# Performance work log

Measured on AMD Instinct MI355X. Metric: run time of the kernel, lower is better.

Reference implementation:

```python
import jax, jax.numpy as jnp
from jax import lax
import numpy as np

D_MODEL = 1024
BATCH = 2
SEQ = 8192
DEPTH = 4

POOL_WINDOWS = (2, 4, 8, 16)
POOL_GROUPS = 4
POOL_W = D_MODEL // 2
POOL_GC = POOL_W // POOL_GROUPS
HEAD_DIM = 64
B_HEADS = 8
B_W = B_HEADS * HEAD_DIM
IDX_HEADS = 8
IDX_DIM = 32
DSA_TOPK = 256
C_HEADS = 8
C_KV_GROUPS = 2
C_W = C_HEADS * HEAD_DIM
KVW = C_KV_GROUPS * HEAD_DIM
CMP_LEN = 32
CMP_STRIDE = 16
SLC_LEN = 64
SLC_N = 16
WIN = 512
FORCE_BONUS = 1e4
N_BRANCH = 3
QBLK = 128
LN_EPS = 1e-5
NEG = -1e30
ALPHA = (2 * DEPTH) ** 0.25
BETA = (8 * DEPTH) ** -0.25

IN_WIDTHS = (POOL_W, POOL_W,
             B_W, HEAD_DIM, HEAD_DIM, B_W,
             IDX_HEADS * IDX_DIM, IDX_DIM, IDX_HEADS,
             C_W, KVW, KVW, KVW, KVW, KVW, KVW,
             C_HEADS * 3, C_W,
             N_BRANCH * D_MODEL)
N_IN = sum(IN_WIDTHS)


def _layernorm(x, g, b):
    xf = x.astype(jnp.float32)
    mu = jnp.mean(xf, axis=-1, keepdims=True)
    var = jnp.mean(jnp.square(xf - mu), axis=-1, keepdims=True)
    return ((xf - mu) * lax.rsqrt(var + LN_EPS) * g + b).astype(x.dtype)


def _masked_softmax(s, mask):
    p = jax.nn.softmax(jnp.where(mask, s.astype(jnp.float32), NEG), axis=-1)
    return p * mask


def _pool_mixer(xa, w, b, scale):
    B_, S, _ = xa.shape
    xg = xa.reshape(B_, S, POOL_GROUPS, POOL_GC)
    c = jnp.pad(jnp.cumsum(xg.astype(jnp.float32), axis=1), ((0, 0), (1, 0), (0, 0), (0, 0)))
    pos = jnp.arange(1, S + 1, dtype=jnp.float32)
    outs = []
    for g, wnd in enumerate(POOL_WINDOWS):
        cg = c[:, :, g]
        lo = jnp.pad(cg[:, :S + 1 - wnd], ((0, 0), (wnd - 1, 0), (0, 0)))
        mean = (cg[:, 1:] - lo) / jnp.minimum(pos, float(wnd))[None, :, None]
        outs.append(mean - xg[:, :, g].astype(jnp.float32))
    pooled = jnp.stack(outs, axis=2).astype(xa.dtype)
    y = jnp.einsum('bsgc,gcd->bsgd', pooled, w) + b
    return y.reshape(B_, S, POOL_W) * scale


def _dsa_mixer(q, k, v, iq, ik, iw):
    B_, S = q.shape[:2]
    topk = min(DSA_TOPK, S // 4)
    nb = S // QBLK
    key_pos = jnp.arange(S)
    gather = jax.vmap(lambda kk, ii: kk[ii])

    def block(i):
        q0 = i * QBLK
        t = q0 + jnp.arange(QBLK)
        qb = lax.dynamic_slice_in_dim(q, q0, QBLK, axis=1)
        iqb = lax.dynamic_slice_in_dim(iq, q0, QBLK, axis=1)
        iwb = lax.dynamic_slice_in_dim(iw, q0, QBLK, axis=1)
        rel = jax.nn.relu(jnp.einsum('bthd,bsd->bths', iqb, ik))
        score = jnp.einsum('bths,bth->bts', rel, iwb).astype(jnp.float32)
        causal = key_pos[None, :] <= t[:, None]
        score = jnp.where(causal[None], score, NEG)
        _, idx = lax.top_k(score, topk)
        kg = gather(k, idx)
        vg = gather(v, idx)
        s = jnp.einsum('bthd,btkd->bthk', qb, kg) * (HEAD_DIM ** -0.5)
        valid = (idx <= t[None, :, None])[:, :, None, :]
        p = _masked_softmax(s, valid).astype(v.dtype)
        return jnp.einsum('bthk,btkd->bthd', p, vg)

    o = lax.map(block, jnp.arange(nb))
    return o.transpose(1, 0, 2, 3, 4).reshape(B_, S, B_W)


def _nsa_mixer(q, kc_tok, vc_tok, ks, vs, kw, vw, gates, pos_k, pos_v, w1k, w2k, w1v, w2v):
    B_, S = q.shape[:2]
    G, R, dh = C_KV_GROUPS, C_HEADS // C_KV_GROUPS, HEAD_DIM
    nb = S // QBLK
    n_c = (S - CMP_LEN) // CMP_STRIDE + 1
    n_s = S // SLC_LEN
    n_sel = min(SLC_N, n_s)
    nk_sel = n_sel * SLC_LEN
    c_start = jnp.arange(n_c) * CMP_STRIDE
    blk_idx = c_start[:, None] + jnp.arange(CMP_LEN)[None, :]

    def compress(tok, pos, w1, w2):
        blk = tok[:, blk_idx] + pos[:, None, :]
        blk = blk.transpose(0, 1, 3, 2, 4).reshape(B_, n_c, G, CMP_LEN * dh)
        h = jax.nn.silu(jnp.einsum('bngf,fe->bnge', blk, w1))
        return jnp.einsum('bnge,ef->bngf', h, w2)

    kcmp = compress(kc_tok, pos_k, w1k, w2k)
    vcmp = compress(vc_tok, pos_v, w1v, w2v)
    cmp_end = c_start + CMP_LEN - 1
    s_start = jnp.arange(n_s) * SLC_LEN
    overlap = ((c_start[:, None] <= s_start[None, :] + SLC_LEN - 1)
               & (cmp_end[:, None] >= s_start[None, :])).astype(jnp.float32)
    ksT = ks.transpose(0, 2, 1, 3)
    vsT = vs.transpose(0, 2, 1, 3)
    kw_pad = jnp.pad(kw, ((0, 0), (WIN, 0), (0, 0), (0, 0)))
    vw_pad = jnp.pad(vw, ((0, 0), (WIN, 0), (0, 0), (0, 0)))
    gather2 = jax.vmap(jax.vmap(lambda kk, ii: kk[ii]))
    sel_j = jnp.arange(n_s)
    scale = HEAD_DIM ** -0.5

    def block(i):
        q0 = i * QBLK
        t = q0 + jnp.arange(QBLK)
        qb = lax.dynamic_slice_in_dim(q, q0, QBLK, axis=1).reshape(B_, QBLK, G, R, dh) * scale
        s_c = jnp.einsum('btgrd,bngd->btgrn', qb, kcmp)
        m_c = (cmp_end[None, :] <= t[:, None])[None, :, None, None, :]
        p_c = _masked_softmax(s_c, m_c)
        o_c = jnp.einsum('btgrn,bngd->btgrd', p_c.astype(vcmp.dtype), vcmp)
        imp = jnp.einsum('btgrn,ns->btgs', p_c, overlap)
        blk_t = t // SLC_LEN
        forced = (sel_j[None, :] == 0) | (sel_j[None, :] == blk_t[:, None]) | (sel_j[None, :] == blk_t[:, None] - 1)
        admissible = s_start[None, :] <= t[:, None]
        imp = imp + jnp.where(forced, FORCE_BONUS, 0.0)[None, :, None, :]
        imp = jnp.where(admissible[None, :, None, :], imp, NEG)
        _, sel = lax.top_k(imp, n_sel)
        tok = (sel[..., None] * SLC_LEN + jnp.arange(SLC_LEN)).reshape(B_, QBLK, G, nk_sel)
        tokT = tok.transpose(0, 2, 1, 3).reshape(B_, G, QBLK * nk_sel)
        kg = gather2(ksT, tokT).reshape(B_, G, QBLK, nk_sel, dh)
        vg = gather2(vsT, tokT).reshape(B_, G, QBLK, nk_sel, dh)
        s_s = jnp.einsum('btgrd,bgtkd->btgrk', qb, kg)
        m_s = (tok <= t[None, :, None, None])[:, :, :, None, :]
        p_s = _masked_softmax(s_s, m_s).astype(vg.dtype)
        o_s = jnp.einsum('btgrk,bgtkd->btgrd', p_s, vg)
        kwb = lax.dynamic_slice_in_dim(kw_pad, q0, QBLK + WIN, axis=1)
        vwb = lax.dynamic_slice_in_dim(vw_pad, q0, QBLK + WIN, axis=1)
        kpos = q0 - WIN + jnp.arange(QBLK + WIN)
        m_w = (kpos[None, :] >= 0) & (kpos[None, :] <= t[:, None]) & (kpos[None, :] > t[:, None] - WIN)
        s_w = jnp.einsum('btgrd,bkgd->btgrk', qb, kwb)
        p_w = _masked_softmax(s_w, m_w[None, :, None, None, :]).astype(vwb.dtype)
        o_w = jnp.einsum('btgrk,bkgd->btgrd', p_w, vwb)
        gb = jax.nn.sigmoid(lax.dynamic_slice_in_dim(gates, q0, QBLK, axis=1)).reshape(B_, QBLK, G, R, 3)
        o = gb[..., 0:1] * o_c + gb[..., 1:2] * o_s + gb[..., 2:3] * o_w
        return o.reshape(B_, QBLK, C_W)

    o = lax.map(block, jnp.arange(nb))
    return o.transpose(1, 0, 2, 3).reshape(B_, S, C_W)


def _layer(x, w_in, b_in, pool_w, pool_b, pool_scale, pos_k, pos_v, w1k, w2k, w1v, w2v,
           w_pa, w_pb, w_pc, w_o, ln_g, ln_b):
    B_, S, _ = x.shape
    u = jnp.einsum('bsd,de->bse', x, w_in) + b_in
    points = [int(p) for p in np.cumsum(IN_WIDTHS)[:-1]]
    (a_x, a_z, b_q, b_k, b_v, b_z, i_q, i_k, i_w, c_q, c_kc, c_vc, c_ks, c_vs,
     c_kw, c_vw, c_g, c_z, g_merge) = jnp.split(u, points, axis=-1)
    y_a = _pool_mixer(a_x, pool_w, pool_b, pool_scale) * jax.nn.silu(a_z)
    y_b = _dsa_mixer(b_q.reshape(B_, S, B_HEADS, HEAD_DIM), b_k, b_v,
                     i_q.reshape(B_, S, IDX_HEADS, IDX_DIM), i_k,
                     i_w * (IDX_HEADS ** -0.5 * IDX_DIM ** -0.5)) * jax.nn.silu(b_z)
    kv = lambda t_: t_.reshape(B_, S, C_KV_GROUPS, HEAD_DIM)
    y_c = _nsa_mixer(c_q.reshape(B_, S, C_HEADS, HEAD_DIM), kv(c_kc), kv(c_vc), kv(c_ks), kv(c_vs),
                     kv(c_kw), kv(c_vw), c_g.reshape(B_, S, C_HEADS, 3),
                     pos_k, pos_v, w1k, w2k, w1v, w2v) * jax.nn.silu(c_z)
    g = jax.nn.sigmoid(g_merge).reshape(B_, S, N_BRANCH, D_MODEL)
    m = (g[:, :, 0] * jnp.einsum('bse,ed->bsd', y_a, w_pa)
         + g[:, :, 1] * jnp.einsum('bse,ed->bsd', y_b, w_pb)
         + g[:, :, 2] * jnp.einsum('bse,ed->bsd', y_c, w_pc))
    out = jnp.einsum('bsd,de->bse', m, w_o)
    return _layernorm(ALPHA * x + out, ln_g, ln_b)


def setup_inputs(seed: int = 0) -> dict:
    key = jax.random.key(seed)
    ks = jax.random.split(key, 19)
    nrm = lambda k, shape, s: jax.random.normal(k, shape, jnp.float32) * s
    L, D = DEPTH, D_MODEL
    return {
        "x": nrm(ks[0], (BATCH, SEQ, D), 1.0),
        "w_in": nrm(ks[1], (L, D, N_IN), D ** -0.5),
        "b_in": nrm(ks[2], (L, N_IN), 0.02),
        "pool_w": nrm(ks[3], (L, POOL_GROUPS, POOL_GC, POOL_GC), POOL_GC ** -0.5),
        "pool_b": nrm(ks[4], (L, POOL_GROUPS, POOL_GC), 0.02),
        "pool_scale": 1.0 + nrm(ks[5], (L, POOL_W), 0.02),
        "cmp_pos_k": nrm(ks[6], (L, CMP_LEN, HEAD_DIM), 0.1),
        "cmp_pos_v": nrm(ks[7], (L, CMP_LEN, HEAD_DIM), 0.1),
        "cmp_w1_k": nrm(ks[8], (L, CMP_LEN * HEAD_DIM, HEAD_DIM), (CMP_LEN * HEAD_DIM) ** -0.5),
        "cmp_w2_k": nrm(ks[9], (L, HEAD_DIM, HEAD_DIM), HEAD_DIM ** -0.5),
        "cmp_w1_v": nrm(ks[10], (L, CMP_LEN * HEAD_DIM, HEAD_DIM), (CMP_LEN * HEAD_DIM) ** -0.5),
        "cmp_w2_v": nrm(ks[11], (L, HEAD_DIM, HEAD_DIM), HEAD_DIM ** -0.5),
        "w_proj_a": nrm(ks[12], (L, POOL_W, D), POOL_W ** -0.5 * BETA),
        "w_proj_b": nrm(ks[13], (L, B_W, D), B_W ** -0.5 * BETA),
        "w_proj_c": nrm(ks[14], (L, C_W, D), C_W ** -0.5 * BETA),
        "w_o": nrm(ks[15], (L, D, D), D ** -0.5 * BETA),
        "ln_g": 1.0 + nrm(ks[16], (L, D), 0.02),
        "ln_b": nrm(ks[17], (L, D), 0.02),
    }


def reference(x, w_in, b_in, pool_w, pool_b, pool_scale, cmp_pos_k, cmp_pos_v, cmp_w1_k, cmp_w2_k,
              cmp_w1_v, cmp_w2_v, w_proj_a, w_proj_b, w_proj_c, w_o, ln_g, ln_b):
    h = x
    for l in range(DEPTH):
        h = _layer(h, w_in[l], b_in[l], pool_w[l], pool_b[l], pool_scale[l],
                   cmp_pos_k[l], cmp_pos_v[l], cmp_w1_k[l], cmp_w2_k[l], cmp_w1_v[l], cmp_w2_v[l],
                   w_proj_a[l], w_proj_b[l], w_proj_c[l], w_o[l], ln_g[l], ln_b[l])
    return h
```

## Files before the change

kernel.hip:

```cpp
#include <hip/hip_runtime.h>
#include <hip/hip_cooperative_groups.h>
#include <cstdio>
#include <cstdint>
namespace cg = cooperative_groups;

typedef _Float16 half_t;
typedef _Float16 h8 __attribute__((ext_vector_type(8)));
typedef _Float16 h4 __attribute__((ext_vector_type(4)));
typedef float f32x4 __attribute__((ext_vector_type(4)));
typedef float f32x16 __attribute__((ext_vector_type(16)));

#define SEQ 8192
#define DM 1024
#define NTOK 16384
#define DEPTH 4
#define NIN 7360
#define NU 7424
#define ALPHA_F 1.681792830507429f
#define NEGF (-1e30f)

#define C_AX 0
#define C_AZ 512
#define C_BQ 1024
#define C_BZ 1536
#define C_CQ 2048
#define C_CZ 2560
#define C_GM 3072
#define C_IQ 6144
#define C_CKC 6400
#define C_CVC 6528
#define C_CKS 6656
#define C_CVS 6784
#define C_CKW 6912
#define C_CVW 7040
#define C_BK 7168
#define C_BV 7232
#define C_IK 7296
#define C_IW 7328
#define C_CG 7336

#define SMEM_BYTES 69632

constexpr size_t OFF_xr = 0;
constexpr size_t OFF_xh = OFF_xr + (((size_t)NTOK*DM*4 + 255) & ~(size_t)255);
constexpr size_t OFF_u = OFF_xh + (((size_t)NTOK*DM*2 + 255) & ~(size_t)255);
constexpr size_t OFF_winT = OFF_u + (((size_t)NTOK*NU*2 + 255) & ~(size_t)255);
constexpr size_t OFF_wpT = OFF_winT + (((size_t)NU*DM*2 + 255) & ~(size_t)255);
constexpr size_t OFF_woT = OFF_wpT + (((size_t)3*DM*512*2 + 255) & ~(size_t)255);
constexpr size_t OFF_poolT = OFF_woT + (((size_t)DM*DM*2 + 255) & ~(size_t)255);
constexpr size_t OFF_w1T = OFF_poolT + (((size_t)4*128*128*2 + 255) & ~(size_t)255);
constexpr size_t OFF_posb = OFF_w1T + (((size_t)2*64*2048*2 + 255) & ~(size_t)255);
constexpr size_t OFF_vsT = OFF_posb + (((size_t)512 + 255) & ~(size_t)255);
constexpr size_t OFF_vwT = OFF_vsT + (((size_t)4*64*SEQ*2 + 255) & ~(size_t)255);
constexpr size_t OFF_kcmp = OFF_vwT + (((size_t)4*64*SEQ*2 + 255) & ~(size_t)255);
constexpr size_t OFF_vcmpT = OFF_kcmp + (((size_t)4*512*64*2 + 255) & ~(size_t)255);
constexpr size_t OFF_ya = OFF_vcmpT + (((size_t)4*64*512*2 + 255) & ~(size_t)255);
constexpr size_t OFF_yb = OFF_ya + (((size_t)NTOK*512*2 + 255) & ~(size_t)255);
constexpr size_t OFF_yc = OFF_yb + (((size_t)NTOK*512*2 + 255) & ~(size_t)255);
constexpr size_t OFF_mm = OFF_yc + (((size_t)NTOK*512*2 + 255) & ~(size_t)255);
constexpr size_t OFF_counters = OFF_mm + (((size_t)NTOK*DM*2 + 255) & ~(size_t)255);
constexpr size_t WS_TOTAL = OFF_counters + (((size_t)32768 + 255) & ~(size_t)255);
struct Params {
  const float* x; const float* w_in; const float* b_in; const float* pool_w; const float* pool_b;
  const float* pool_scale; const float* pos_k; const float* pos_v; const float* w1k; const float* w2k;
  const float* w1v; const float* w2v; const float* wpa; const float* wpb; const float* wpc;
  const float* wo; const float* ln_g; const float* ln_b;
  float* out;
  char* ws;
};
typedef const __attribute__((address_space(4))) unsigned long long* kargp_t;
struct KP {
  kargp_t kp;
  __device__ __forceinline__ const float* x() const { return (const float*)(const __attribute__((address_space(1))) float*)kp[0]; }
  __device__ __forceinline__ const float* w_in() const { return (const float*)(const __attribute__((address_space(1))) float*)kp[1]; }
// ... 101 lines not shown
#pragma unroll
      for (int i = 0; i < 4; ++i) ra[i] = loadA(lr + 32 * i, kk);
#pragma unroll
      for (int i = 0; i < NB; ++i) rb[i] = loadB(lr + 32 * i, kk);
    }
#pragma unroll
    for (int s = 0; s < 4; ++s) {
      h8 af[2], bf[NI];
#pragma unroll
      for (int mi = 0; mi < 2; ++mi)
        af[mi] = *(const h8*)&sA[(wm * 64 + mi * 32 + (lane & 31)) * 72 + s * 16 + (lane >> 5) * 8];
#pragma unroll
      for (int ni = 0; ni < NI; ++ni)
        bf[ni] = *(const h8*)&sB[(wn * (NI * 32) + ni * 32 + (lane & 31)) * 72 + s * 16 + (lane >> 5) * 8];
#pragma unroll
      for (int mi = 0; mi < 2; ++mi)
#pragma unroll
        for (int ni = 0; ni < NI; ++ni)
          acc[mi][ni] = __builtin_amdgcn_mfma_f32_32x32x16_f16(af[mi], bf[ni], acc[mi][ni], 0, 0, 0);
    }
  }
#pragma unroll
  for (int mi = 0; mi < 2; ++mi)
#pragma unroll
    for (int ni = 0; ni < NI; ++ni)
#pragma unroll
      for (int r = 0; r < 16; ++r) {
        const int row = wm * 64 + mi * 32 + (r & 3) + 8 * (r >> 2) + 4 * (lane >> 5);
        const int col = wn * (NI * 32) + ni * 32 + (lane & 31);
        epi(mi, ni, r, row, col, acc[mi][ni][r]);
      }
}

template <class CM>
__device__ __forceinline__ void tconv_tile(const float* __restrict__ src, int lds_, half_t* __restrict__ dst, int ldd,
                                           int n0, int k0, CM cmap, char* smem) {
  float* t = (float*)smem;
  int tid = threadIdx.x;
  asm volatile("" : "+v"(tid));
  {
    const int n = tid & 63;
    const int c = cmap(n0 + n);
#pragma unroll 4
    for (int i = 0; i < 16; ++i) {
      const int k = (tid >> 6) + 4 * i;
      t[k * 65 + n] = (c >= 0) ? src[(size_t)(k0 + k) * lds_ + c] : 0.f;
    }
  }
  __syncthreads();
#pragma unroll
  for (int i = 0; i < 2; ++i) {
    const int idx = tid + 256 * i;
    const int n = idx >> 3, kc = (idx & 7) * 8;
    h8 v;
#pragma unroll
    for (int j = 0; j < 8; ++j) v[j] = (half_t)t[(kc + j) * 65 + n];
    *(h8*)&dst[(size_t)(n0 + n) * ldd + k0 + kc] = v;
  }
  __syncthreads();
}

__device__ __forceinline__ void ln_rows(const KP& p, int lprev, bool final_) {
  int tid = threadIdx.x;
  asm volatile("" : "+v"(tid));
  const int lane = tid & 63, wid = tid >> 6;
  const int gw = blockIdx.x * 4 + wid, nw = gridDim.x * 4;
// ... 87 lines not shown
        sb += pq[f + 1] * wq[(size_t)(f + 1) * 64];
        sc_ += pq[f + 2] * wq[(size_t)(f + 2) * 64];
        sd += pq[f + 3] * wq[(size_t)(f + 3) * 64];
      }
      const float s = (sa + sb) + (sc_ + sd);
      red[tid] = s;
      __syncthreads();
      if (tid < 64) p.posb()[kv * 64 + tid] = red[tid] + red[tid + 64] + red[tid + 128] + red[tid + 192];
      __syncthreads();
    }
  }
}

template <class F>
__device__ __forceinline__ void xcd_schedule(int* q, int xcc, int ngroups, int gsize, char* smem, F f) {
  int* s_item = (int*)(smem + SMEM_BYTES - 16);
#pragma unroll 1
  for (int dy = 0; dy < 8; ++dy) {
    const int y = (xcc + dy) & 7;
    for (;;) {
      if (threadIdx.x == 0) *s_item = atomicAdd(&q[y], 1);
      __syncthreads();
      const int i = *s_item;
      __syncthreads();
      const int grp = (i / gsize) * 8 + y;
      if (grp >= ngroups) break;
      f(grp, i % gsize);
    }
  }
}

__device__ __forceinline__ void phase_inproj(const KP& p, int l, char* smem, int* q, int xcc) {
  const float* bias = p.b_in() + (size_t)l * NIN;
  xcd_schedule(q, xcc, 128, 64, smem, [&](int grp, int within) __attribute__((always_inline)) {
    const int mt = (grp & 15) * 8 + (within & 7), nt = (grp >> 4) * 8 + (within >> 3);
    if (nt >= 58) return;
    const int m0 = mt * 128, n0 = nt * 128;
    const half_t* A = p.xh() + (size_t)m0 * DM;
    const half_t* B = p.winT() + (size_t)n0 * DM;
    int tidx = threadIdx.x;
    asm volatile("" : "+v"(tidx));
    const int lane = tidx & 63, wn = (tidx >> 6) & 1;
    float bv[2];
#pragma unroll
    for (int ni = 0; ni < 2; ++ni) {
      const int oc = orig_col(n0 + wn * 64 + ni * 32 + (lane & 31));
      bv[ni] = oc >= 0 ? bias[oc] : 0.f;
    }
    half_t* vT = (nt == 53) ? p.vsT() : ((nt == 55) ? p.vwT() : nullptr);
    gemm_tile<2>(
        DM, [&](int r, int k) { return *(const uint4*)(A + (size_t)r * DM + k); },
        [&](int r, int k) { return *(const uint4*)(B + (size_t)r * DM + k); },
        [&](int mi, int ni, int r, int row, int col, float v) {
          const half_t hv = (half_t)(v + bv[ni]);
          const int tok = m0 + row;
          p.u()[(size_t)tok * NU + n0 + col] = hv;
          if (vT) {
            const int b = tok >> 13, t = tok & 8191;
            vT[((size_t)(b * 2 + (col >> 6)) * 64 + (col & 63)) * SEQ + t] = hv;
          }
        },
        smem);
  });
}

__device__ __forceinline__ void pool_item(const KP& p, int l, int item, char* smem) {
  const int g = item & 3, mt = item >> 2;
  const int m0 = mt * 128;
  const int wnd = 2 << g;
  const half_t* B = p.poolT() + (size_t)g * 128 * 128;
  int tidx = threadIdx.x;
  asm volatile("" : "+v"(tidx));
  const int lane = tidx & 63, wn = (tidx >> 6) & 1;
  float pb[2], ps[2];
#pragma unroll
  for (int ni = 0; ni < 2; ++ni) {
    const int d = wn * 64 + ni * 32 + (lane & 31);
    pb[ni] = p.pool_b()[(size_t)l * 512 + g * 128 + d];
    ps[ni] = p.pool_scale()[(size_t)l * 512 + g * 128 + d];
  }
  gemm_tile<2>(
      128,
      [&](int r, int k) {
// ... 118 lines not shown
      float a = 0.f;
#pragma unroll
      for (int h = 0; h < 8; ++h) a += iw[h] * (float)qf[h][e];
      const half_t hi = (half_t)a;
      qlh[e] = hi;
      qll[e] = (half_t)(a - (float)hi);
    }
  }
  __syncthreads();
  const int nkt = (t0 + 16 + 31) >> 5;

  auto loadk = [&](int kt, h8* a) __attribute__((always_inline)) {
#pragma unroll
    for (int i = 0; i < 2; ++i)
      a[i] = *(const h8*)(ub + (size_t)(kt * 32 + i * 16 + (lane & 15)) * NU + C_IK + hq * 8);
  };
  auto scores = [&](const h8* a, float* sc) __attribute__((always_inline)) {
#pragma unroll
    for (int i = 0; i < 2; ++i) {
      f32x4 acc = {0.f, 0.f, 0.f, 0.f};
      acc = __builtin_amdgcn_mfma_f32_16x16x32_f16(a[i], qll, acc, 0, 0, 0);
      acc = __builtin_amdgcn_mfma_f32_16x16x32_f16(a[i], qlh, acc, 0, 0, 0);
#pragma unroll
      for (int h = 0; h < 8; ++h) {
        f32x4 d = {0.f, 0.f, 0.f, 0.f};
        d = __builtin_amdgcn_mfma_f32_16x16x32_f16(a[i], qf[h], d, 0, 0, 0);
#pragma unroll
        for (int r = 0; r < 4; ++r) acc[r] = __builtin_fmaf(__builtin_fabsf(d[r]), iw[h], acc[r]);
      }
#pragma unroll
      for (int r = 0; r < 4; ++r) sc[i * 4 + r] = acc[r];
    }
  };
  auto mkkey = [&](float s, int key) __attribute__((always_inline)) -> unsigned long long {
    s = s + 0.f;
    uint32_t u_ = __float_as_uint(s);
    u_ = (u_ & 0x80000000u) ? ~u_ : (u_ | 0x80000000u);
    return ((unsigned long long)u_ << 16) | (unsigned long long)(8191 - key);
  };
  auto run_level = [&](int level) __attribute__((always_inline)) {
    const int shift = 40 - 8 * level;
    for (int i = tid; i < 4096; i += 256) hist[i] = 0u;
    __syncthreads();
    {
      const unsigned long long mypfx = pfx[mytok];
      const bool act = state[mytok] == 1;
      h8 na[2];
      if (wid < nkt) loadk(wid, na);
      for (int kt = wid; kt < nkt; kt += 4) {
        h8 ca[2];
#pragma unroll
        for (int i = 0; i < 2; ++i) ca[i] = na[i];
        loadk(kt + 4 < nkt ? kt + 4 : kt, na);
        float sc[8];
        scores(ca, sc);
        if (act) {
#pragma unroll
          for (int q = 0; q < 8; ++q) {
            const int key = kt * 32 + (q >> 2) * 16 + 4 * hq + (q & 3);
            if (key <= myt) {
              const unsigned long long k48 = mkkey(sc[q], key);
              if (level == 0 || (k48 >> (shift + 8)) == mypfx)
                atomicAdd(&hist[mytok * 256 + (int)((k48 >> shift) & 255ull)], 1u);
            }
          }
        }
      }
    }
    __syncthreads();
    {
      int rem = 0;
      for (int j = 0; j < 4; ++j) {
        const int tk = wid * 4 + j;
        if (state[tk] != 1) continue;
        const uint32_t* hrow = hist + tk * 256;
        const uint4 hv = *(const uint4*)&hrow[252 - 4 * lane];
        const int c = (int)(hv.x + hv.y + hv.z + hv.w);
        int cum = c;
#pragma unroll
        for (int o = 1; o < 64; o <<= 1) {
          int v = __shfl_up(cum, o);
          if (lane >= o) cum += v;
        }
        const int nd = need[tk];
        const unsigned long long mask = __ballot(cum >= nd);
        const int L = mask ? (int)__builtin_ctzll(mask) : 63;
        int running = cum - c, bstar, cb;
        if (running + (int)hv.w >= nd) { bstar = 255 - 4 * lane; cb = hv.w; }
        else {
          running += hv.w;
          if (running + (int)hv.z >= nd) { bstar = 254 - 4 * lane; cb = hv.z; }
          else {
            running += hv.z;
            if (running + (int)hv.y >= nd) { bstar = 253 - 4 * lane; cb = hv.y; }
            else { running += hv.y; bstar = 252 - 4 * lane; cb = hv.x; }
          }
// ... 2 lines not shown
        const int nd2 = nd - running;
        const bool fin = (cb == nd2) || (level == 5);
        if (lane == 0) {
          const unsigned long long np = (pfx[tk] << 8) | (unsigned long long)bstar;
          if (fin) { state[tk] = 0; tkey[tk] = np << shift; }
          else { need[tk] = nd2; pfx[tk] = np; }
        }
        if (!fin) rem++;
      }
      if (lane == 0 && rem) atomicAdd(&nrem[level], rem);
    }
    __syncthreads();
  };

  run_level(0);
  run_level(1);
  {
    const int st0 = state[mytok];
    const unsigned long long mytk = tkey[mytok];
    const unsigned long long myp16 = pfx[mytok];
    h8 na[2];
    if (wid < nkt) loadk(wid, na);
    for (int kt = wid; kt < nkt; kt += 4) {
      h8 ca[2];
#pragma unroll
      for (int i = 0; i < 2; ++i) ca[i] = na[i];
      loadk(kt + 4 < nkt ? kt + 4 : kt, na);
      float sc[8];
      scores(ca, sc);
#pragma unroll
      for (int q = 0; q < 8; ++q) {
        const int key = kt * 32 + (q >> 2) * 16 + 4 * hq + (q & 3);
        if (key <= myt) {
          const unsigned long long k48 = mkkey(sc[q], key);
          bool take, isc = false;
          if (st0 == 0) take = k48 >= mytk;
          else {
            const unsigned long long p16 = k48 >> 32;
            take = p16 > myp16;
            isc = p16 == myp16;
          }
          if (take) {
            const int pos = atomicAdd(&cnt[mytok], 1);
            if (pos < 256) sel[mytok * 256 + pos] = (unsigned short)key;
          } else if (isc) {
            const int pos = atomicAdd(&ccnt[mytok], 1);
            if (pos < DSA_CAP) cand[mytok * 128 + pos] = k48;
          }
        }
      }
    }
  }
  __syncthreads();
  {
    int nov = 0;
    for (int j = 0; j < 4; ++j) {
      const int tk = wid * 4 + j;
      if (state[tk] != 1) continue;
      const int nc = ccnt[tk];
      if (nc > DSA_CAP) {
        nov++;
        if (lane == 0) { ovf[tk] = 1; pf16[tk] = (int)pfx[tk]; }
        continue;
      }
      const int nd = need[tk];
      const unsigned long long k0 = (lane < nc) ? cand[tk * 128 + lane] : 0ull;
      const unsigned long long k1 = (lane + 64 < nc) ? cand[tk * 128 + lane + 64] : 0ull;
      int r0 = 0, r1 = 0;
      for (int q = 0; q < nc; ++q) {
        const unsigned long long kq = cand[tk * 128 + q];
        r0 += (kq > k0) ? 1 : 0;
        r1 += (kq > k1) ? 1 : 0;
      }
      if (lane < nc && r0 < nd) {
        const int pos = atomicAdd(&cnt[tk], 1);
        if (pos < 256) sel[tk * 256 + pos] = (unsigned short)(8191 - (int)(k0 & 0xFFFFull));
      }
      if (lane + 64 < nc && r1 < nd) {
        const int pos = atomicAdd(&cnt[tk], 1);
        if (pos < 256) sel[tk * 256 + pos] = (unsigned short)(8191 - (int)(k1 & 0xFFFFull));
// ... 167 lines not shown
}
typedef unsigned int u32x4 __attribute__((ext_vector_type(4)));
typedef unsigned int u32x2 __attribute__((ext_vector_type(2)));
struct StageRegs {
  u32x4 k0, k1, v0, v1;
};
template <bool HASV>
__device__ __forceinline__ void load_stage(StageRegs& r, const half_t* __restrict__ Kb, int ldk,
                                           const half_t* __restrict__ VT, int ldv, int key0, int tid) {
  const int row = tid >> 3, c = tid & 7;
  r.k0 = *(const u32x4*)(Kb + (size_t)(key0 + row) * ldk + c * 8);
  r.k1 = *(const u32x4*)(Kb + (size_t)(key0 + row + 32) * ldk + c * 8);
  if (HASV) {
    r.v0 = *(const u32x4*)(VT + (size_t)row * ldv + key0 + c * 8);
    r.v1 = *(const u32x4*)(VT + (size_t)(row + 32) * ldv + key0 + c * 8);
  }
}
template <bool HASV>
__device__ __forceinline__ void write_stage(const StageRegs& r, half_t* Ks, half_t* Vs, int tid) {
  const int row = tid >> 3, c = tid & 7;
  *(u32x4*)&Ks[row * 72 + c * 8] = r.k0;
  *(u32x4*)&Ks[(row + 32) * 72 + c * 8] = r.k1;
  if (HASV) {
    const int ks = c >> 1, a = c & 1;
    u32x2 lo, hi;
    lo[0] = r.v0[0]; lo[1] = r.v0[1]; hi[0] = r.v0[2]; hi[1] = r.v0[3];
    *(u32x2*)&Vs[row * 72 + ks * 16 + a * 4] = lo;
    *(u32x2*)&Vs[row * 72 + ks * 16 + 8 + a * 4] = hi;
    lo[0] = r.v1[0]; lo[1] = r.v1[1]; hi[0] = r.v1[2]; hi[1] = r.v1[3];
    *(u32x2*)&Vs[(row + 32) * 72 + ks * 16 + a * 4] = lo;
    *(u32x2*)&Vs[(row + 32) * 72 + ks * 16 + 8 + a * 4] = hi;
  }
}
template <bool ONLINE, bool HASV, class VF>
__device__ __forceinline__ void dense_block(DState& st, const half_t* Ks, const half_t* Vs, const h8* qf, int key0,
                                            int flag, VF valid, float fixed_m, float fixed_invl, f32x16* pout,
                                            int lane) {
  const int h = lane >> 5, c = lane & 31;
  f32x16 s[2];
#pragma unroll
  for (int kt = 0; kt < 2; ++kt) {
#pragma unroll
    for (int r = 0; r < 16; ++r) s[kt][r] = 0.f;
#pragma unroll
    for (int ks = 0; ks < 4; ++ks) {
      const h8 a = *(const h8*)&Ks[(32 * kt + c) * 72 + 16 * ks + 8 * h];
      s[kt] = __builtin_amdgcn_mfma_f32_32x32x16_f16(a, qf[ks], s[kt], 0, 0, 0);
    }
  }
  float cm = NEGF;
#pragma unroll
  for (int kt = 0; kt < 2; ++kt)
#pragma unroll
    for (int r = 0; r < 16; ++r) {
      const int key = key0 + 32 * kt + (r & 3) + 8 * (r >> 2) + 4 * h;
      const float v = valid(key, flag) ? s[kt][r] : NEGF;
      s[kt][r] = v;
      cm = fmaxf(cm, v);
    }
  float mnew;
  if (ONLINE) {
    cm = fmaxf(cm, __shfl_xor(cm, 32));
    mnew = fmaxf(st.m, cm);
    const float alpha = __builtin_amdgcn_exp2f(st.m - mnew);
    st.m = mnew;
    st.l *= alpha;
    if (HASV) {
#pragma unroll
      for (int dt = 0; dt < 2; ++dt)
#pragma unroll
        for (int r = 0; r < 16; ++r) st.o[dt][r] *= alpha;
    }
  } else {
    mnew = fixed_m;
  }
  float ps = 0.f;
#pragma unroll
  for (int kt = 0; kt < 2; ++kt)
#pragma unroll
    for (int r = 0; r < 16; ++r) {
      float e = __builtin_amdgcn_exp2f(s[kt][r] - mnew);
      if (!ONLINE) e *= fixed_invl;
      s[kt][r] = e;
      ps += e;
    }
  st.l += ps;
  if (pout) { pout[0] = s[0]; pout[1] = s[1]; }
  if (HASV) {
#pragma unroll
    for (int ks = 0; ks < 4; ++ks) {
      h8 pf;
#pragma unroll
      for (int jj = 0; jj < 8; ++jj) pf[jj] = (half_t)s[ks >> 1][8 * (ks & 1) + jj];
#pragma unroll
      for (int dt = 0; dt < 2; ++dt) {
        const h8 vf = *(const h8*)&Vs[(32 * dt + c) * 72 + 16 * ks + 8 * h];
        st.o[dt] = __builtin_amdgcn_mfma_f32_32x32x16_f16(vf, pf, st.o[dt], 0, 0, 0);
      }
    }
  }
}
template <bool ONLINE, bool HASV, bool WANTP, class PRE, class VF, class PO>
__device__ __forceinline__ void run_dense(DState& st, const half_t* __restrict__ Kb, int ldk,
                                          const half_t* __restrict__ VT, int ldv, int blk_lo, int blk_hi, const h8* qf,
                                          PRE pre, VF valid, float fixed_m, float fixed_invl, PO post, char* smem,
                                          int tid) {
  half_t* Ks = (half_t*)smem;
  half_t* Vs = Ks + 64 * 72;
  const int lane = tid & 63;
  StageRegs sr;
  load_stage<HASV>(sr, Kb, ldk, VT, ldv, blk_lo * 64, tid);
  for (int blk = blk_lo; blk <= blk_hi; ++blk) {
    __syncthreads();
    write_stage<HASV>(sr, Ks, Vs, tid);
    __syncthreads();
    const int nb = blk < blk_hi ? blk + 1 : blk;
    load_stage<HASV>(sr, Kb, ldk, VT, ldv, nb * 64, tid);
    const int flag = pre(blk);
    if (__ballot(flag != 0) != 0ull) {
      f32x16 pp[2];
      dense_block<ONLINE, HASV>(st, Ks, Vs, qf, blk * 64, flag, valid, fixed_m, fixed_invl,
                                WANTP ? pp : (f32x16*)nullptr, lane);
      if (WANTP) post(blk * 64, pp);
    }
  }
}

__device__ __forceinline__ void nsa_item(const KP& p, int b, int g, int tile, char* smem) {
  int tid = threadIdx.x;
  asm volatile("" : "+v"(tid));
  const int lane = tid & 63, wid = tid >> 6;
  const int t0 = tile * 32;
  const int tw0 = t0 + 8 * wid;
  const int col = lane & 31, h = lane >> 5;
  const int j = col >> 2, r4 = col & 3;
  const int tj = tw0 + j;
  const int head = g * 4 + r4;
  float* impA = (float*)(smem + 18432 + wid * 8320);
  float* impB = impA + 1024;
  unsigned long long* msk = (unsigned long long*)(smem + 18432 + 4 * 8320 + wid * 128);
  const half_t* ub = p.u() + (size_t)b * SEQ * NU;
  const half_t* urow = ub + (size_t)tj * NU;
  h8 qf[4];
#pragma unroll
  for (int ks = 0; ks < 4; ++ks) {
    qf[ks] = *(const h8*)(urow + C_CQ + head * 64 + 16 * ks + 8 * h);
#pragma unroll
    for (int e = 0; e < 8; ++e) qf[ks][e] = (half_t)((float)qf[ks][e] * 0.18033688f);
  }
  float gate[3];
#pragma unroll
  for (int i = 0; i < 3; ++i) gate[i] = sigmoidf_((float)urow[C_CG + head * 3 + i]);
  f32x16 res[2];
#pragma unroll
  for (int dt = 0; dt < 2; ++dt)
#pragma unroll
    for (int r = 0; r < 16; ++r) res[dt][r] = 0.f;
  for (int i = lane; i < 2080; i += 64) impA[i] = 0.f;
  DState st;
  auto nopost = [&](int, f32x16*) __attribute__((always_inline)) {};

  {
    const int nmax_j = (tj >= 31) ? ((tj - 31) >> 4) : -1;
    const int bhi = (t0 >> 4) >> 6;
    const half_t* Kc = p.kcmp() + (size_t)(b * 2 + g) * 512 * 64;
    const half_t* Vc = p.vcmpT() + (size_t)(b * 2 + g) * 64 * 512;
    auto pre = [&](int) __attribute__((always_inline)) { return 1; };
    auto vfn = [&](int n, int) __attribute__((always_inline)) { return n <= nmax_j; };
    ds_reset(st);
    run_dense<true, false, false>(st, Kc, 64, (const half_t*)nullptr, 0, 0, bhi, qf, pre, vfn, 0.f, 0.f, nopost, smem, tid);
    float lt = st.l;
    lt += __shfl_xor(lt, 32);
    const float mfix = st.m;
    const float invl = lt > 0.f ? 1.f / lt : 0.f;
    ds_reset(st);
    auto post = [&](int n0, f32x16* pp) __attribute__((always_inline)) {
#pragma unroll
      for (int kt = 0; kt < 2; ++kt)
#pragma unroll
        for (int qd = 0; qd < 4; ++qd) {
          float a = pp[kt][4 * qd] + pp[kt][4 * qd + 1] + pp[kt][4 * qd + 2] + pp[kt][4 * qd + 3];
          float bb = pp[kt][4 * qd + 3];
          a += __shfl_xor(a, 1); a += __shfl_xor(a, 2);
          bb += __shfl_xor(bb, 1); bb += __shfl_xor(bb, 2);
          if (r4 == 0) {
            const int sblk = (n0 >> 2) + 8 * kt + 2 * qd + h;
            impA[j * 128 + sblk] = a;
            impB[j * 132 + sblk + 1] = bb;
          }
        }
    };
    run_dense<false, true, true>(st, Kc, 64, Vc, 512, 0, bhi, qf, pre, vfn, mfix, invl, post, smem, tid);
#pragma unroll
    for (int dt = 0; dt < 2; ++dt)
#pragma unroll
      for (int r = 0; r < 16; ++r) res[dt][r] += gate[0] * st.o[dt][r];
  }
  __builtin_amdgcn_wave_barrier();
#pragma unroll 1
  for (int jj = 0; jj < 8; ++jj) {
    const int t = tw0 + jj;
    const int blk = t >> 6;
    uint32_t k0, k1;
    {
      const int s0 = lane, s1 = lane + 64;
      const float i0 = impA[jj * 128 + s0] + impB[jj * 132 + s0];
      const float i1 = impA[jj * 128 + s1] + impB[jj * 132 + s1];
      auto mk = [&](float im, int s) __attribute__((always_inline)) -> uint32_t {
        if (s > blk) return 0u;
        uint32_t kk = ((__float_as_uint(im) >> 1) & ~127u) | (uint32_t)(127 - s) | 0x40000000u;
        if (s == 0 || s == blk || s == blk - 1) kk |= 0x80000000u;
        return kk;
      };
      k0 = mk(i0, s0); k1 = mk(i1, s1);
    }
    unsigned long long lo = 0ull, hi = 0ull;
    for (int it = 0; it < 16; ++it) {
      uint32_t mxk = k0 > k1 ? k0 : k1;
#pragma unroll
      for (int o = 32; o > 0; o >>= 1) {
        const uint32_t ov = (uint32_t)__shfl_xor((int)mxk, o);
        mxk = ov > mxk ? ov : mxk;
      }
      mxk = (uint32_t)__builtin_amdgcn_readfirstlane((int)mxk);
      if (mxk == 0u) break;
      const int s = 127 - (int)(mxk & 127u);
      if (s < 64) lo |= 1ull << s; else hi |= 1ull << (s - 64);
      if (s == lane) k0 = 0u;
      if (s == lane + 64) k1 = 0u;
    }
    if (lane == 0) { msk[jj * 2] = lo; msk[jj * 2 + 1] = hi; }
  }
  __builtin_amdgcn_wave_barrier();
  const unsigned long long mylo = msk[j * 2], myhi = msk[j * 2 + 1];
  {
    const half_t* Ksel = ub + C_CKS + g * 64;
    const half_t* Vsel = p.vsT() + (size_t)(b * 2 + g) * 64 * SEQ;
    auto pre = [&](int blk) __attribute__((always_inline)) {
      const unsigned long long mm_ = (blk < 64) ? mylo : myhi;
      return (int)((mm_ >> (blk & 63)) & 1ull);
    };
    auto vfn = [&](int key, int flag) __attribute__((always_inline)) { return flag != 0 && key <= tj; };
    ds_reset(st);
    run_dense<true, true, false>(st, Ksel, NU, Vsel, SEQ, 0, (t0 + 31) >> 6, qf, pre, vfn, 0.f, 0.f, nopost, smem, tid);
    float lt = st.l;
    lt += __shfl_xor(lt, 32);
    const float sc = lt > 0.f ? gate[1] / lt : 0.f;
#pragma unroll
    for (int dt = 0; dt < 2; ++dt)
#pragma unroll
      for (int r = 0; r < 16; ++r) res[dt][r] += sc * st.o[dt][r];
  }
  {
    const half_t* Kw = ub + C_CKW + g * 64;
    const half_t* Vw = p.vwT() + (size_t)(b * 2 + g) * 64 * SEQ;
    auto pre = [&](int blk) __attribute__((always_inline)) {
      return (int)((blk * 64 <= tj) && (blk * 64 + 63 > tj - 512));
    };
    auto vfn = [&](int key, int) __attribute__((always_inline)) { return key <= tj && key > tj - 512; };
    ds_reset(st);
    run_dense<true, true, false>(st, Kw, NU, Vw, SEQ, max(0, t0 - 511) >> 6, (t0 + 31) >> 6, qf, pre, vfn, 0.f, 0.f,
                                 nopost, smem, tid);
    float lt = st.l;
    lt += __shfl_xor(lt, 32);
    const float sc = lt > 0.f ? gate[2] / lt : 0.f;
#pragma unroll
    for (int dt = 0; dt < 2; ++dt)
#pragma unroll
      for (int r = 0; r < 16; ++r) res[dt][r] += sc * st.o[dt][r];
  }
  half_t* yrow = p.yc() + (size_t)(b * SEQ + tj) * 512 + head * 64;
#pragma unroll
  for (int dt = 0; dt < 2; ++dt)
#pragma unroll
    for (int qd = 0; qd < 4; ++qd) {
      const int d = 32 * dt + 8 * qd + 4 * h;
      const h4 z = *(const h4*)(urow + C_CZ + head * 64 + d);
      h4 ov;
#pragma unroll
      for (int e = 0; e < 4; ++e) ov[e] = (half_t)(res[dt][4 * qd + e] * siluf_((float)z[e]));
      *(h4*)(yrow + d) = ov;
    }
  __syncthreads();
}

__device__ __forceinline__ void phase_nsa(const KP& p, char* smem, int* q, int xcc) {
  xcd_schedule(q, xcc, 1024, 1, smem, [&](int grp, int) __attribute__((always_inline)) {
    const int y = grp & 7, k = grp >> 3;
    const int b = y & 1, g = (y >> 1) & 1, tile = 255 - (k * 2 + (y >> 2));
    nsa_item(p, b, g, tile, smem);
  });
}

__device__ __forceinline__ void phase_merge(const KP& p, char* smem, int* q, int xcc) {
  xcd_schedule(q, xcc, 32, 64, smem, [&](int grp, int within) __attribute__((always_inline)) {
    const int mt = (grp & 15) * 8 + (within & 7), nt = (grp >> 4) * 8 + (within >> 3);
    const int m0 = mt * 128, n0 = nt * 64;
    f32x16 tot[2];
#pragma unroll
    for (int i = 0; i < 2; ++i)
#pragma unroll
      for (int r = 0; r < 16; ++r) tot[i][r] = 0.f;
#pragma unroll
    for (int br = 0; br < 3; ++br) {
      const half_t* A = (br == 0 ? p.ya() : (br == 1 ? p.yb() : p.yc())) + (size_t)m0 * 512;
      const half_t* B = p.wpT() + (size_t)br * DM * 512 + (size_t)n0 * 512;
      gemm_tile<1>(
          512, [&](int r, int k) { return *(const uint4*)(A + (size_t)r * 512 + k); },
          [&](int r, int k) { return *(const uint4*)(B + (size_t)r * 512 + k); },
          [&](int mi, int ni, int r, int row, int col, float v) {
            const float gz = (float)p.u()[(size_t)(m0 + row) * NU + C_GM + br * 1024 + n0 + col];
            tot[mi][r] += sigmoidf_(gz) * v;
          },
          smem);
    }
    int tidx = threadIdx.x;
    asm volatile("" : "+v"(tidx));
    const int lane = tidx & 63, wid = tidx >> 6, wm = wid >> 1, wn = wid & 1;
#pragma unroll
    for (int mi = 0; mi < 2; ++mi)
#pragma unroll
      for (int r = 0; r < 16; ++r) {
        const int row = wm * 64 + mi * 32 + (r & 3) + 8 * (r >> 2) + 4 * (lane >> 5);
        const int col = wn * 32 + (lane & 31);
        p.mm()[(size_t)(m0 + row) * DM + n0 + col] = (half_t)tot[mi][r];
      }
  });
}

__device__ __forceinline__ void phase_outproj(const KP& p, char* smem, int* q, int xcc) {
  xcd_schedule(q, xcc, 16, 64, smem, [&](int grp, int within) __attribute__((always_inline)) {
    const int mt = (grp & 15) * 8 + (within & 7), nt = (within >> 3);
    const int m0 = mt * 128, n0 = nt * 128;
    const half_t* A = p.mm() + (size_t)m0 * DM;
    const half_t* B = p.woT() + (size_t)n0 * DM;
    gemm_tile<2>(
        DM, [&](int r, int k) { return *(const uint4*)(A + (size_t)r * DM + k); },
        [&](int r, int k) { return *(const uint4*)(B + (size_t)r * DM + k); },
        [&](int mi, int ni, int r, int row, int col, float v) {
          const size_t xi = (size_t)(m0 + row) * DM + n0 + col;
          ((float*)p.u())[xi] = ALPHA_F * p.xr()[xi] + v;
        },
        smem);
  });
}


#define XB_TMO      128
#define XB_XCNT(j)  (256  + 64 * (j))
#define XB_XSUB(j)  (1280 + 64 * (j))
#define XB_XGEN(j)  (2304 + 64 * (j))
#define XB_TOP      3328
#define XB_TOPGEN   3392
#define XCD_BAR_WORDS 3456
#define XB_SPIN_CAP (1u << 20)
#define LAS __attribute__((address_space(3)))
__device__ __forceinline__ unsigned xb_ld(unsigned* p)              { return __hip_atomic_load(p, __ATOMIC_RELAXED, __HIP_MEMORY_SCOPE_AGENT); }
__device__ __forceinline__ unsigned xb_add(unsigned* p, unsigned v) { return __hip_atomic_fetch_add(p, v, __ATOMIC_RELAXED, __HIP_MEMORY_SCOPE_AGENT); }
__device__ __forceinline__ unsigned xb_xcc_id() { return (unsigned)__builtin_amdgcn_s_getreg((3 << 11) | 20) & 0xFu; }
// ... 135 lines not shown
```

Measured before the change: 7.595 ms.

## Enlarge GEMM tiles, cheapen top-k radix keys, skip masking and rescale in full blocks

```diff
diff --git a/kernel.hip b/kernel.hip
--- a/kernel.hip
+++ b/kernel.hip
@@ -39,7 +39,7 @@
 #define C_IW 7328
 #define C_CG 7336
 
-#define SMEM_BYTES 69632
+#define SMEM_BYTES 73728
 
 constexpr size_t OFF_xr = 0;
 constexpr size_t OFF_xh = OFF_xr + (((size_t)NTOK*DM*4 + 255) & ~(size_t)255);
@@ -207,6 +207,70 @@
       }
 }
 
+template <class LA, class LB, class EP>
+__device__ __forceinline__ void gemm_tile_big(int K, LA loadA, LB loadB, EP epi, char* smem) {
+  half_t* sA = (half_t*)smem;
+  half_t* sB = sA + 256 * 72;
+  int tid = threadIdx.x;
+  asm volatile("" : "+v"(tid));
+  const int lane = tid & 63, wid = tid >> 6;
+  const int wm = wid >> 1, wn = wid & 1;
+  f32x16 acc[4][2];
+#pragma unroll
+  for (int i = 0; i < 4; ++i)
+#pragma unroll
+    for (int j = 0; j < 2; ++j)
+#pragma unroll
+      for (int r = 0; r < 16; ++r) acc[i][j][r] = 0.f;
+  const int lr = tid >> 3, lc = (tid & 7) * 8;
+  uint4 ra[8], rb[4];
+#pragma unroll
+  for (int i = 0; i < 8; ++i) ra[i] = loadA(lr + 32 * i, lc);
+#pragma unroll
+  for (int i = 0; i < 4; ++i) rb[i] = loadB(lr + 32 * i, lc);
+  const int nk = K >> 6;
+  for (int kt = 0; kt < nk; ++kt) {
+    __syncthreads();
+#pragma unroll
+    for (int i = 0; i < 8; ++i) *(uint4*)&sA[(lr + 32 * i) * 72 + lc] = ra[i];
+#pragma unroll
+    for (int i = 0; i < 4; ++i) *(uint4*)&sB[(lr + 32 * i) * 72 + lc] = rb[i];
+    __syncthreads();
+    if (kt + 1 < nk) {
+      const int kk = (kt + 1) * 64 + lc;
+#pragma unroll
+      for (int i = 0; i < 8; ++i) ra[i] = loadA(lr + 32 * i, kk);
+#pragma unroll
+      for (int i = 0; i < 4; ++i) rb[i] = loadB(lr + 32 * i, kk);
+    }
+#pragma unroll
+    for (int s = 0; s < 4; ++s) {
+      h8 af[4], bf[2];
+#pragma unroll
+      for (int mi = 0; mi < 4; ++mi)
+        af[mi] = *(const h8*)&sA[(wm * 128 + mi * 32 + (lane & 31)) * 72 + s * 16 + (lane >> 5) * 8];
+#pragma unroll
+      for (int ni = 0; ni < 2; ++ni)
+        bf[ni] = *(const h8*)&sB[(wn * 64 + ni * 32 + (lane & 31)) * 72 + s * 16 + (lane >> 5) * 8];
+#pragma unroll
+      for (int mi = 0; mi < 4; ++mi)
+#pragma unroll
+        for (int ni = 0; ni < 2; ++ni)
+          acc[mi][ni] = __builtin_amdgcn_mfma_f32_32x32x16_f16(af[mi], bf[ni], acc[mi][ni], 0, 0, 0);
+    }
+  }
+#pragma unroll
+  for (int mi = 0; mi < 4; ++mi)
+#pragma unroll
+    for (int ni = 0; ni < 2; ++ni)
+#pragma unroll
+      for (int r = 0; r < 16; ++r) {
+        const int row = wm * 128 + mi * 32 + (r & 3) + 8 * (r >> 2) + 4 * (lane >> 5);
+        const int col = wn * 64 + ni * 32 + (lane & 31);
+        epi(mi, ni, r, row, col, acc[mi][ni][r]);
+      }
+}
+
 template <class CM>
 __device__ __forceinline__ void tconv_tile(const float* __restrict__ src, int lds_, half_t* __restrict__ dst, int ldd,
                                            int n0, int k0, CM cmap, char* smem) {
@@ -360,10 +424,10 @@
 
 __device__ __forceinline__ void phase_inproj(const KP& p, int l, char* smem, int* q, int xcc) {
   const float* bias = p.b_in() + (size_t)l * NIN;
-  xcd_schedule(q, xcc, 128, 64, smem, [&](int grp, int within) __attribute__((always_inline)) {
-    const int mt = (grp & 15) * 8 + (within & 7), nt = (grp >> 4) * 8 + (within >> 3);
+  xcd_schedule(q, xcc, 128, 32, smem, [&](int grp, int within) __attribute__((always_inline)) {
+    const int mt = (grp & 15) * 4 + (within & 3), nt = (grp >> 4) * 8 + (within >> 2);
     if (nt >= 58) return;
-    const int m0 = mt * 128, n0 = nt * 128;
+    const int m0 = mt * 256, n0 = nt * 128;
     const half_t* A = p.xh() + (size_t)m0 * DM;
     const half_t* B = p.winT() + (size_t)n0 * DM;
     int tidx = threadIdx.x;
@@ -376,7 +440,7 @@
       bv[ni] = oc >= 0 ? bias[oc] : 0.f;
     }
     half_t* vT = (nt == 53) ? p.vsT() : ((nt == 55) ? p.vwT() : nullptr);
-    gemm_tile<2>(
+    gemm_tile_big(
         DM, [&](int r, int k) { return *(const uint4*)(A + (size_t)r * DM + k); },
         [&](int r, int k) { return *(const uint4*)(B + (size_t)r * DM + k); },
         [&](int mi, int ni, int r, int row, int col, float v) {
@@ -561,6 +625,11 @@
       for (int r = 0; r < 4; ++r) sc[i * 4 + r] = acc[r];
     }
   };
+  auto skey = [&](float s) __attribute__((always_inline)) -> uint32_t {
+    s = s + 0.f;
+    const uint32_t u_ = __float_as_uint(s);
+    return (u_ & 0x80000000u) ? ~u_ : (u_ | 0x80000000u);
+  };
   auto mkkey = [&](float s, int key) __attribute__((always_inline)) -> unsigned long long {
     s = s + 0.f;
     uint32_t u_ = __float_as_uint(s);
@@ -588,9 +657,15 @@
           for (int q = 0; q < 8; ++q) {
             const int key = kt * 32 + (q >> 2) * 16 + 4 * hq + (q & 3);
             if (key <= myt) {
-              const unsigned long long k48 = mkkey(sc[q], key);
-              if (level == 0 || (k48 >> (shift + 8)) == mypfx)
-                atomicAdd(&hist[mytok * 256 + (int)((k48 >> shift) & 255ull)], 1u);
+              if (level < 2) {
+                const uint32_t u32 = skey(sc[q]);
+                if (level == 0) atomicAdd(&hist[mytok * 256 + (int)(u32 >> 24)], 1u);
+                else if ((u32 >> 24) == (uint32_t)mypfx) atomicAdd(&hist[mytok * 256 + (int)((u32 >> 16) & 255u)], 1u);
+              } else {
+                const unsigned long long k48 = mkkey(sc[q], key);
+                if ((k48 >> (shift + 8)) == mypfx)
+                  atomicAdd(&hist[mytok * 256 + (int)((k48 >> shift) & 255ull)], 1u);
+              }
             }
           }
         }
@@ -659,20 +734,20 @@
       for (int q = 0; q < 8; ++q) {
         const int key = kt * 32 + (q >> 2) * 16 + 4 * hq + (q & 3);
         if (key <= myt) {
-          const unsigned long long k48 = mkkey(sc[q], key);
+          const uint32_t u32 = skey(sc[q]);
           bool take, isc = false;
-          if (st0 == 0) take = k48 >= mytk;
+          if (st0 == 0) take = (((unsigned long long)u32 << 16) | (unsigned long long)(8191 - key)) >= mytk;
           else {
-            const unsigned long long p16 = k48 >> 32;
-            take = p16 > myp16;
-            isc = p16 == myp16;
+            const uint32_t p16 = u32 >> 16;
+            take = p16 > (uint32_t)myp16;
+            isc = p16 == (uint32_t)myp16;
           }
           if (take) {
             const int pos = atomicAdd(&cnt[mytok], 1);
             if (pos < 256) sel[mytok * 256 + pos] = (unsigned short)key;
           } else if (isc) {
             const int pos = atomicAdd(&ccnt[mytok], 1);
-            if (pos < DSA_CAP) cand[mytok * 128 + pos] = k48;
+            if (pos < DSA_CAP) cand[mytok * 128 + pos] = ((unsigned long long)u32 << 16) | (unsigned long long)(8191 - key);
           }
         }
       }
@@ -906,7 +981,7 @@
     *(u32x2*)&Vs[(row + 32) * 72 + ks * 16 + 8 + a * 4] = hi;
   }
 }
-template <bool ONLINE, bool HASV, class VF>
+template <bool ONLINE, bool HASV, bool FAST, class VF>
 __device__ __forceinline__ void dense_block(DState& st, const half_t* Ks, const half_t* Vs, const h8* qf, int key0,
                                             int flag, VF valid, float fixed_m, float fixed_invl, f32x16* pout,
                                             int lane) {
@@ -928,7 +1003,7 @@
 #pragma unroll
     for (int r = 0; r < 16; ++r) {
       const int key = key0 + 32 * kt + (r & 3) + 8 * (r >> 2) + 4 * h;
-      const float v = valid(key, flag) ? s[kt][r] : NEGF;
+      const float v = (FAST ? (flag != 0) : valid(key, flag)) ? s[kt][r] : NEGF;
       s[kt][r] = v;
       cm = fmaxf(cm, v);
     }
@@ -936,14 +1011,16 @@
   if (ONLINE) {
     cm = fmaxf(cm, __shfl_xor(cm, 32));
     mnew = fmaxf(st.m, cm);
-    const float alpha = __builtin_amdgcn_exp2f(st.m - mnew);
-    st.m = mnew;
-    st.l *= alpha;
-    if (HASV) {
-#pragma unroll
-      for (int dt = 0; dt < 2; ++dt)
-#pragma unroll
-        for (int r = 0; r < 16; ++r) st.o[dt][r] *= alpha;
+    if (__ballot(mnew > st.m) != 0ull) {
+      const float alpha = __builtin_amdgcn_exp2f(st.m - mnew);
+      st.m = mnew;
+      st.l *= alpha;
+      if (HASV) {
+#pragma unroll
+        for (int dt = 0; dt < 2; ++dt)
+#pragma unroll
+          for (int r = 0; r < 16; ++r) st.o[dt][r] *= alpha;
+      }
     }
   } else {
     mnew = fixed_m;
@@ -974,10 +1051,10 @@
     }
   }
 }
-template <bool ONLINE, bool HASV, bool WANTP, class PRE, class VF, class PO>
+template <bool ONLINE, bool HASV, bool WANTP, class PRE, class FU, class VF, class PO>
 __device__ __forceinline__ void run_dense(DState& st, const half_t* __restrict__ Kb, int ldk,
                                           const half_t* __restrict__ VT, int ldv, int blk_lo, int blk_hi, const h8* qf,
-                                          PRE pre, VF valid, float fixed_m, float fixed_invl, PO post, char* smem,
+                                          PRE pre, FU full, VF valid, float fixed_m, float fixed_invl, PO post, char* smem,
                                           int tid) {
   half_t* Ks = (half_t*)smem;
   half_t* Vs = Ks + 64 * 72;
@@ -993,8 +1070,12 @@
     const int flag = pre(blk);
     if (__ballot(flag != 0) != 0ull) {
       f32x16 pp[2];
-      dense_block<ONLINE, HASV>(st, Ks, Vs, qf, blk * 64, flag, valid, fixed_m, fixed_invl,
-                                WANTP ? pp : (f32x16*)nullptr, lane);
+      if (full(blk))
+        dense_block<ONLINE, HASV, true>(st, Ks, Vs, qf, blk * 64, flag, valid, fixed_m, fixed_invl,
+                                        WANTP ? pp : (f32x16*)nullptr, lane);
+      else
+        dense_block<ONLINE, HASV, false>(st, Ks, Vs, qf, blk * 64, flag, valid, fixed_m, fixed_invl,
+                                         WANTP ? pp : (f32x16*)nullptr, lane);
       if (WANTP) post(blk * 64, pp);
     }
   }
@@ -1040,9 +1121,11 @@
     const half_t* Kc = p.kcmp() + (size_t)(b * 2 + g) * 512 * 64;
     const half_t* Vc = p.vcmpT() + (size_t)(b * 2 + g) * 64 * 512;
     auto pre = [&](int) __attribute__((always_inline)) { return 1; };
+    const int nmax_w = (tw0 >= 31) ? ((tw0 - 31) >> 4) : -1;
+    auto fullc = [&](int blk) __attribute__((always_inline)) { return blk * 64 + 63 <= nmax_w; };
     auto vfn = [&](int n, int) __attribute__((always_inline)) { return n <= nmax_j; };
     ds_reset(st);
-    run_dense<true, false, false>(st, Kc, 64, (const half_t*)nullptr, 0, 0, bhi, qf, pre, vfn, 0.f, 0.f, nopost, smem, tid);
+    run_dense<true, false, false>(st, Kc, 64, (const half_t*)nullptr, 0, 0, bhi, qf, pre, fullc, vfn, 0.f, 0.f, nopost, smem, tid);
     float lt = st.l;
     lt += __shfl_xor(lt, 32);
     const float mfix = st.m;
@@ -1064,7 +1147,7 @@
           }
         }
     };
-    run_dense<false, true, true>(st, Kc, 64, Vc, 512, 0, bhi, qf, pre, vfn, mfix, invl, post, smem, tid);
+    run_dense<false, true, true>(st, Kc, 64, Vc, 512, 0, bhi, qf, pre, fullc, vfn, mfix, invl, post, smem, tid);
 #pragma unroll
     for (int dt = 0; dt < 2; ++dt)
 #pragma unroll
@@ -1116,7 +1199,8 @@
     };
     auto vfn = [&](int key, int flag) __attribute__((always_inline)) { return flag != 0 && key <= tj; };
     ds_reset(st);
-    run_dense<true, true, false>(st, Ksel, NU, Vsel, SEQ, 0, (t0 + 31) >> 6, qf, pre, vfn, 0.f, 0.f, nopost, smem, tid);
+    auto fulls = [&](int blk) __attribute__((always_inline)) { return blk * 64 + 63 <= tw0; };
+    run_dense<true, true, false>(st, Ksel, NU, Vsel, SEQ, 0, (t0 + 31) >> 6, qf, pre, fulls, vfn, 0.f, 0.f, nopost, smem, tid);
     float lt = st.l;
     lt += __shfl_xor(lt, 32);
     const float sc = lt > 0.f ? gate[1] / lt : 0.f;
@@ -1133,7 +1217,8 @@
     };
     auto vfn = [&](int key, int) __attribute__((always_inline)) { return key <= tj && key > tj - 512; };
     ds_reset(st);
-    run_dense<true, true, false>(st, Kw, NU, Vw, SEQ, max(0, t0 - 511) >> 6, (t0 + 31) >> 6, qf, pre, vfn, 0.f, 0.f,
+    auto fullw = [&](int blk) __attribute__((always_inline)) { return blk * 64 + 63 <= tw0 && blk * 64 > tw0 + 7 - 512; };
+    run_dense<true, true, false>(st, Kw, NU, Vw, SEQ, max(0, t0 - 511) >> 6, (t0 + 31) >> 6, qf, pre, fullw, vfn, 0.f, 0.f,
                                  nopost, smem, tid);
     float lt = st.l;
     lt += __shfl_xor(lt, 32);
@@ -1167,24 +1252,27 @@
 }
 
 __device__ __forceinline__ void phase_merge(const KP& p, char* smem, int* q, int xcc) {
-  xcd_schedule(q, xcc, 32, 64, smem, [&](int grp, int within) __attribute__((always_inline)) {
-    const int mt = (grp & 15) * 8 + (within & 7), nt = (grp >> 4) * 8 + (within >> 3);
-    const int m0 = mt * 128, n0 = nt * 64;
-    f32x16 tot[2];
+  xcd_schedule(q, xcc, 16, 64, smem, [&](int grp, int within) __attribute__((always_inline)) {
+    const int mt = (grp & 15) * 8 + (within & 7), nt = (within >> 3);
+    const int m0 = mt * 128, n0 = nt * 128;
+    f32x16 tot[2][2];
 #pragma unroll
     for (int i = 0; i < 2; ++i)
 #pragma unroll
-      for (int r = 0; r < 16; ++r) tot[i][r] = 0.f;
-#pragma unroll
+      for (int jn = 0; jn < 2; ++jn)
+#pragma unroll
+        for (int r = 0; r < 16; ++r) tot[i][jn][r] = 0.f;
+#pragma unroll 1
     for (int br = 0; br < 3; ++br) {
       const half_t* A = (br == 0 ? p.ya() : (br == 1 ? p.yb() : p.yc())) + (size_t)m0 * 512;
       const half_t* B = p.wpT() + (size_t)br * DM * 512 + (size_t)n0 * 512;
-      gemm_tile<1>(
+      const half_t* G = p.u() + (size_t)m0 * NU + C_GM + br * 1024 + n0;
+      gemm_tile<2>(
           512, [&](int r, int k) { return *(const uint4*)(A + (size_t)r * 512 + k); },
           [&](int r, int k) { return *(const uint4*)(B + (size_t)r * 512 + k); },
           [&](int mi, int ni, int r, int row, int col, float v) {
-            const float gz = (float)p.u()[(size_t)(m0 + row) * NU + C_GM + br * 1024 + n0 + col];
-            tot[mi][r] += sigmoidf_(gz) * v;
+            const float gz = (float)G[(size_t)row * NU + col];
+            tot[mi][ni][r] += sigmoidf_(gz) * v;
           },
           smem);
     }
@@ -1194,11 +1282,13 @@
 #pragma unroll
     for (int mi = 0; mi < 2; ++mi)
 #pragma unroll
-      for (int r = 0; r < 16; ++r) {
-        const int row = wm * 64 + mi * 32 + (r & 3) + 8 * (r >> 2) + 4 * (lane >> 5);
-        const int col = wn * 32 + (lane & 31);
-        p.mm()[(size_t)(m0 + row) * DM + n0 + col] = (half_t)tot[mi][r];
-      }
+      for (int ni = 0; ni < 2; ++ni)
+#pragma unroll
+        for (int r = 0; r < 16; ++r) {
+          const int row = wm * 64 + mi * 32 + (r & 3) + 8 * (r >> 2) + 4 * (lane >> 5);
+          const int col = wn * 64 + ni * 32 + (lane & 31);
+          p.mm()[(size_t)(m0 + row) * DM + n0 + col] = (half_t)tot[mi][ni][r];
+        }
   });
 }
 
```

New measurement: 7.081 ms. -6.8%, faster.
